# Kernel optimization log

Hardware: AMD Instinct MI355X
Metric: run time of the kernel (lower is better)

Reference implementation:

```python
import math
import jax
import jax.numpy as jnp
from jax import lax

D_MODEL = 2048
BATCH = 2
SEQ = 4096
DEPTH = 4
DEC_BATCH = 32
DEC_SEQ = 4
PAST_LEN = 16384

N_BRANCH = 4
BRANCH_WIDTH = D_MODEL // 2
GLA_HEADS = 4
GLA_QK = BRANCH_WIDTH // 2
GLA_V = BRANCH_WIDTH
GLA_DK = GLA_QK // GLA_HEADS
GLA_DV = GLA_V // GLA_HEADS
GLA_GATE_RANK = 16
GLA_TAU = 16.0
GLA_CHUNK = 64
SWA_HEAD_DIM = 64
SWA_Q_HEADS = BRANCH_WIDTH // SWA_HEAD_DIM
SWA_KV_HEADS = 2
WINDOW = 128
SWA_BLOCK = 128
RWKV_HEAD = 64
RWKV_HEADS = BRANCH_WIDTH // RWKV_HEAD
RWKV_DECAY_RANK = 64
RWKV_A_RANK = 64
RWKV_GATE_RANK = 128
RWKV_SIZES = (BRANCH_WIDTH, BRANCH_WIDTH, BRANCH_WIDTH, RWKV_DECAY_RANK, RWKV_A_RANK, RWKV_GATE_RANK)
RWKV_COLS = 3 * BRANCH_WIDTH + RWKV_DECAY_RANK + RWKV_A_RANK + RWKV_GATE_RANK
MEM_TOKENS = 256
MEM_HEADS = 4
MEM_HEAD_DIM = BRANCH_WIDTH // MEM_HEADS
D_FF = -(-8 * D_MODEL // (3 * 256)) * 256
DEEPNORM_ALPHA = (2 * DEPTH) ** 0.25
DEEPNORM_BETA = (8 * DEPTH) ** -0.25
NEG = -1e30
IN_SIZES = (GLA_QK, GLA_QK, GLA_V, GLA_V, GLA_GATE_RANK,
            SWA_Q_HEADS * SWA_HEAD_DIM, SWA_KV_HEADS * SWA_HEAD_DIM, SWA_KV_HEADS * SWA_HEAD_DIM,
            RWKV_COLS, MEM_HEADS * MEM_HEAD_DIM, N_BRANCH * D_MODEL)


def _split(u, sizes):
    pts, acc = [], 0
    for s in sizes[:-1]:
        acc += s
        pts.append(acc)
    return jnp.split(u, pts, axis=-1)


def _heads(t, h):
    return t.reshape(t.shape[:-1] + (h, t.shape[-1] // h))


def layer_norm(x, g, b, eps=1e-5):
    xf = x.astype(jnp.float32)
    mu = xf.mean(-1, keepdims=True)
    var = jnp.mean(jnp.square(xf - mu), -1, keepdims=True)
    return ((xf - mu) * lax.rsqrt(var + eps) * g + b).astype(x.dtype)


def head_norm(o, g, b, eps):
    of = o.astype(jnp.float32)
    mu = of.mean(-1, keepdims=True)
    var = jnp.mean(jnp.square(of - mu), -1, keepdims=True)
    n = (of - mu) * lax.rsqrt(var + eps)
    return n.reshape(o.shape[:-2] + (-1,)) * g + b


def alibi_slopes():
    return 2.0 ** (-8.0 * jnp.arange(1, SWA_Q_HEADS + 1, dtype=jnp.float32) / SWA_Q_HEADS)


def sink_softmax(s, sink):
    m = jnp.maximum(s.max(-1, keepdims=True), sink)
    p = jnp.exp(s - m)
    return p / (p.sum(-1, keepdims=True) + jnp.exp(sink - m))


def gla_chunked(q, k, v, log_a, s0):
    B, L, H, _ = q.shape
    C = math.gcd(GLA_CHUNK, L)
    n = L // C

    def to_chunks(t):
        return t.reshape(B, n, C, H, t.shape[-1]).transpose(1, 0, 3, 2, 4)

    causal = jnp.tril(jnp.ones((C, C), dtype=bool))

    def step(S, inp):
        qi, ki, vi, ai = inp
        b = jnp.cumsum(ai, axis=-2)
        q_dec = qi * jnp.exp(b)
        att = jnp.einsum('bhtk,bhsk->bhts', q_dec, ki * jnp.exp(-b))
        att = jnp.where(causal, att, 0.0)
        o = jnp.einsum('bhts,bhsv->bhtv', att, vi) + jnp.einsum('bhtk,bhkv->bhtv', q_dec, S)
        b_last = b[:, :, -1:, :]
        S = (jnp.exp(b_last[:, :, 0, :])[..., None] * S
             + jnp.einsum('bhsk,bhsv->bhkv', ki * jnp.exp(b_last - b), vi))
        return S, o

    S, o = lax.scan(step, s0, (to_chunks(q), to_chunks(k), to_chunks(v), to_chunks(log_a)))
    return o.transpose(1, 0, 3, 2, 4).reshape(B, L, H, v.shape[-1]), S


def swa_banded(q, k, v, sinks):
    B, L, HQ, D = q.shape
    KV = k.shape[2]
    G = HQ // KV
    T = SWA_BLOCK
    nb = L // T
    qb = q.reshape(B, nb, T, KV, G, D)

    def with_prev(t):
        tb = t.reshape(B, nb, T, KV, D)
        prev = jnp.concatenate([jnp.zeros_like(tb[:, :1]), tb[:, :-1]], axis=1)
        return jnp.concatenate([prev, tb], axis=2)

    k2, v2 = with_prev(k), with_prev(v)
    s = jnp.einsum('bntkgd,bnskd->bnkgts', qb, k2).astype(jnp.float32) * SWA_HEAD_DIM ** -0.5
    dist = T + jnp.arange(T)[:, None] - jnp.arange(2 * T)[None, :]
    valid = (dist >= 0) & (dist <= WINDOW)
    valid = valid[None] & ((jnp.arange(nb) > 0)[:, None, None] | (jnp.arange(2 * T) >= T)[None, None, :])
    slopes = alibi_slopes().reshape(KV, G, 1, 1)
    s = jnp.where(valid[None, :, None, None], s - slopes * dist, NEG)
    p = sink_softmax(s, sinks.astype(jnp.float32).reshape(KV, G, 1, 1))
    o = jnp.einsum('bnkgts,bnskd->bntkgd', p.astype(v.dtype), v2)
    return o.reshape(B, L, HQ, D)


def swa_with_buffer(q, k, v, kbuf, vbuf, sinks):
    B, L, HQ, D = q.shape
    KV = k.shape[2]
    G = HQ // KV
    W = kbuf.shape[1]
    kc = jnp.concatenate([kbuf.astype(k.dtype), k], axis=1)
    vc = jnp.concatenate([vbuf.astype(v.dtype), v], axis=1)
    s = jnp.einsum('btkgd,bskd->bkgts', q.reshape(B, L, KV, G, D), kc).astype(jnp.float32) * SWA_HEAD_DIM ** -0.5
    dist = W + jnp.arange(L)[:, None] - jnp.arange(W + L)[None, :]
    valid = (dist >= 0) & (dist <= WINDOW)
    slopes = alibi_slopes().reshape(KV, G, 1, 1)
    s = jnp.where(valid, s - slopes * dist, NEG)
    p = sink_softmax(s, sinks.astype(jnp.float32).reshape(KV, G, 1, 1))
    o = jnp.einsum('bkgts,bskd->btkgd', p.astype(v.dtype), vc).reshape(B, L, HQ, D)
    return o, kc[:, L:], vc[:, L:]


def rwkv7_scan(r, w, k, v, kk, a, s0):
    def step(S, inp):
        rt, wt, kt, vt, kkt, at = inp
        S = (S * wt[:, :, None, :]
             - jnp.einsum('bhvk,bhk->bhv', S, kkt)[..., None] * (kkt * at)[:, :, None, :]
             + vt[..., None] * kt[:, :, None, :])
        return S, jnp.einsum('bhvk,bhk->bhv', S, rt)

    xs = tuple(t.transpose(1, 0, 2, 3) for t in (r, w, k, v, kk, a))
    S, y = lax.scan(step, s0, xs)
    return y.transpose(1, 0, 2, 3), S


def rwkv7_branch(ru, prev, s0, p):
    B, L, _ = ru.shape
    f32 = jnp.float32
    shifted = jnp.concatenate([prev.astype(ru.dtype), ru[:, :-1]], axis=1)
    xm = (ru + (shifted - ru) * p['rwkv_mu']).astype(f32)
    r, k, v, wd, ad, gd = _split(xm, RWKV_SIZES)
    log_w = -jax.nn.softplus(-(p['rwkv_w0'] + jnp.tanh(wd) @ p['rwkv_w2'])) - 0.5
    decay = jnp.exp(-jnp.exp(log_w))
    a = jax.nn.sigmoid(p['rwkv_a0'] + ad @ p['rwkv_a2'])
    g = jax.nn.sigmoid(gd) @ p['rwkv_g2']
    kk = _heads(k * p['rwkv_k_k'], RWKV_HEADS)
    kk = kk / jnp.maximum(jnp.sqrt(jnp.sum(kk * kk, axis=-1, keepdims=True)), 1e-12)
    k = k * (1.0 + (a - 1.0) * p['rwkv_k_a'])
    rh, kh, vh, ah, wh = (_heads(t, RWKV_HEADS) for t in (r, k, v, a, decay))
    y, S = rwkv7_scan(rh, wh, kh, vh, kk, ah, s0.astype(f32))
    y = head_norm(y, p['rwkv_ln_g'], p['rwkv_ln_b'], 64e-5)
    bonus = (jnp.sum(rh * kh * p['rwkv_r_k'], axis=-1, keepdims=True) * vh).reshape(B, L, BRANCH_WIDTH)
    out = (y + bonus) * g
    return out.astype(ru.dtype), S.astype(s0.dtype), ru[:, -1:]


def mem_attend(q, mk, mv):
    s = jnp.einsum('bthd,bmhd->bhtm', q, mk.astype(q.dtype)).astype(jnp.float32) * MEM_HEAD_DIM ** -0.5
    pr = jax.nn.softmax(s, axis=-1)
    return jnp.einsum('bhtm,bmhd->bthd', pr.astype(q.dtype), mv.astype(q.dtype))


def trunk_layer(h, p, mem_k, mem_v, gla_s0, rwkv_s0, rwkv_prev, swa_kbuf, swa_vbuf):
    B, L, _ = h.shape
    f32 = jnp.float32
    u = h @ p['w_in']
    gq, gk, gv, gr, ga, sq, sk, sv, ru, mq, gpre = _split(u, IN_SIZES)

    log_a = jax.nn.log_sigmoid((ga @ p['gla_a_up'] + p['gla_a_b']).astype(f32)) / GLA_TAU
    o_a, gla_s = gla_chunked(_heads(gq, GLA_HEADS).astype(f32) * GLA_DK ** -0.5,
                             _heads(gk, GLA_HEADS).astype(f32),
                             _heads(gv, GLA_HEADS).astype(f32),
                             _heads(log_a, GLA_HEADS), gla_s0.astype(f32))
    o_a = (head_norm(o_a, p['gla_norm_g'], p['gla_norm_b'], 1e-5) * jax.nn.silu(gr.astype(f32))).astype(h.dtype)

    q_b = _heads(sq, SWA_Q_HEADS)
    k_b = _heads(sk, SWA_KV_HEADS)
    v_b = _heads(sv, SWA_KV_HEADS)
    if swa_kbuf is None:
        o_b = swa_banded(q_b, k_b, v_b, p['swa_sinks'])
        new_kbuf, new_vbuf = k_b[:, L - WINDOW:], v_b[:, L - WINDOW:]
    else:
        o_b, new_kbuf, new_vbuf = swa_with_buffer(q_b, k_b, v_b, swa_kbuf, swa_vbuf, p['swa_sinks'])
    o_b = o_b.reshape(B, L, BRANCH_WIDTH).astype(h.dtype)

    o_c, rwkv_s, rwkv_last = rwkv7_branch(ru, rwkv_prev, rwkv_s0, p)

    o_m = mem_attend(_heads(mq, MEM_HEADS), mem_k, mem_v).reshape(B, L, BRANCH_WIDTH).astype(h.dtype)

    branches = jnp.stack([o_a, o_b, o_c.astype(h.dtype), o_m], axis=2)
    gate = jax.nn.sigmoid(gpre.reshape(B, L, N_BRANCH, D_MODEL) + p['gate_b'])
    merged = jnp.einsum('btnd,btnd->btd', gate, jnp.einsum('btnw,nwd->btnd', branches, p['w_branch']))
    x = layer_norm(DEEPNORM_ALPHA * h + merged @ p['w_out'], p['ln1_g'], p['ln1_b'])

    gg, uu = jnp.split(x @ p['w_gu'], 2, axis=-1)
    x = layer_norm(DEEPNORM_ALPHA * x + (jax.nn.silu(gg) * uu) @ p['w_down'], p['ln2_g'], p['ln2_b'])
    return x, new_kbuf, new_vbuf, gla_s, rwkv_s, rwkv_last


def setup_inputs(seed: int = 0) -> dict:
    key = jax.random.key(seed)
# ... rest of the reference not shown
```

## Files before the change

### kernel.hip

```cpp
#include <hip/hip_runtime.h>
#include <cstdio>
#include <cstdint>
#include <cstring>

#define LAS __attribute__((address_space(3)))
typedef unsigned short bf16_t;
typedef short bf16x8 __attribute__((ext_vector_type(8)));
typedef float f32x4 __attribute__((ext_vector_type(4)));
typedef float f32x2 __attribute__((ext_vector_type(2)));
typedef unsigned u32x4 __attribute__((ext_vector_type(4)));
typedef unsigned u32x2 __attribute__((ext_vector_type(2)));

constexpr int DM = 2048, NL = 4;
constexpr int PB = 2, PS = 4096, MP = PB * PS;
constexpr int SB = 32, SS = 4, MS = SB * SS;
constexpr int MT = MP + MS;
constexpr int MPAD = 8448;
constexpr int NIN = 16912, NINP = 17152;
constexpr int U_GQ = 0, U_GK = 512, U_GV = 1024, U_GR = 2048, U_GA = 3072, U_SQ = 3328, U_SK = 4352, U_SV = 4480, U_RU = 4608, U_MQ = 7936, U_GP = 8960;
constexpr int RWC = 3328, BW = 1024, DFF = 5632, MEMT = 256;
constexpr float ALPHA = 1.681792830507429f;

constexpr size_t O_YP = 0;
constexpr size_t O_YS = O_YP + (size_t)MP * DM;
// ... 14 lines not shown

constexpr size_t al256(size_t x) { return (x + 255) & ~(size_t)255; }
constexpr size_t WS_CTL = 0;
constexpr size_t WS_WIN = 65536;
constexpr size_t WS_WMEM = WS_WIN + (size_t)NL * NINP * DM * 2;
constexpr size_t WS_WBR = WS_WMEM + (size_t)NL * DM * DM * 2;
constexpr size_t WS_WOUT = WS_WBR + (size_t)NL * 4 * DM * BW * 2;
constexpr size_t WS_WGU = WS_WOUT + (size_t)NL * DM * DM * 2;
constexpr size_t WS_WDN = WS_WGU + (size_t)NL * 2 * DFF * DM * 2;
constexpr size_t WS_HF = WS_WDN + (size_t)NL * DM * DFF * 2;
constexpr size_t WS_HB = WS_HF + (size_t)MPAD * DM * 4;
constexpr size_t WS_U = WS_HB + (size_t)MPAD * DM * 2;
constexpr size_t WS_BR = WS_U + (size_t)MPAD * NINP * 2;
constexpr size_t WS_MG = WS_BR + (size_t)4 * MPAD * BW * 2;
constexpr size_t WS_MGB = WS_MG + (size_t)MPAD * DM * 4;
constexpr size_t WS_Y = WS_MGB + (size_t)MPAD * DM * 2;
constexpr size_t WS_X1F = WS_Y + (size_t)MPAD * DM * 4;
constexpr size_t WS_X1B = WS_X1F + (size_t)MPAD * DM * 4;
constexpr size_t WS_ACT = WS_X1B + (size_t)MPAD * DM * 2;
constexpr size_t WS_MEMB = WS_ACT + (size_t)MPAD * DFF * 2;
constexpr size_t WS_MKB = WS_MEMB + (size_t)512 * DM * 2;
constexpr size_t WS_MVT = WS_MKB + (size_t)NL * 512 * 1024 * 2;
constexpr size_t WS_SC = WS_MVT + (size_t)NL * 8 * 256 * 256 * 2;
constexpr size_t WS_PB = WS_SC + (size_t)8 * 4096 * 256 * 4;
constexpr size_t WS_RW = WS_PB + (size_t)8 * 4096 * 256 * 2;
constexpr size_t RW_ARR = (size_t)MPAD * BW * 4;
constexpr int GL_NCH = 512 + 128;
constexpr size_t WS_GLQD = WS_RW + 8 * RW_ARR;
constexpr size_t WS_GLKH = WS_GLQD + (size_t)GL_NCH * 8192 * 2;
constexpr size_t WS_GLE = WS_GLKH + (size_t)GL_NCH * 8192 * 2;
constexpr size_t WS_GLVT = WS_GLE + (size_t)GL_NCH * 4096 * 2;
constexpr size_t WS_GLGC = WS_GLVT + (size_t)GL_NCH * 16384 * 2;
constexpr int RB_NCH = PB * 16 * 256 + SB * 16;
constexpr int RB_EL = 9216;
constexpr int RB_QP = 4608, RB_KHP = 5760, RB_VT = 7296, RB_EP = 8832;
constexpr size_t WS_RB = WS_GLGC + (size_t)GL_NCH * 128 * 4;
constexpr size_t WS_RAW = WS_RB + (size_t)RB_NCH * RB_EL * 2;
constexpr size_t WS_LRW = WS_RAW + (size_t)2 * MPAD * BW * 2;
constexpr size_t WS_END = WS_LRW + (size_t)NL * 16 * 64 * 256 * 2;

__device__ __forceinline__ float bf2f(bf16_t b) { return __uint_as_float(((unsigned)b) << 16); }
typedef __bf16 bf16v2_t __attribute__((ext_vector_type(2)));
__device__ __forceinline__ unsigned pk2(float lo, float hi) { const f32x2 v = {lo, hi}; return __builtin_bit_cast(unsigned, __builtin_convertvector(v, bf16v2_t)); }
__device__ __forceinline__ bf16_t f2bf(float f) { return (bf16_t)(pk2(f, 0.f) & 0xffffu); }
__device__ __forceinline__ f32x4 ld4bf(const bf16_t* p) { const u32x2 w = *(const u32x2*)p; return (f32x4){__uint_as_float(w.x << 16), __uint_as_float(w.x & 0xffff0000u), __uint_as_float(w.y << 16), __uint_as_float(w.y & 0xffff0000u)}; }
__device__ __forceinline__ float wave_sum(float v) {
#pragma unroll
    for (int o = 32; o > 0; o >>= 1) v += __shfl_xor(v, o, 64);
    return v;
}
__device__ __forceinline__ float wave_max(float v) {
#pragma unroll
    for (int o = 32; o > 0; o >>= 1) v = fmaxf(v, __shfl_xor(v, o, 64));
    return v;
}
__device__ __forceinline__ float sigmoidf_(float x) { return __builtin_amdgcn_rcpf(1.0f + __expf(-x)); }
__device__ __forceinline__ void unpack8(const u32x4 w, float (&x)[8]) {
    x[0] = __uint_as_float(w.x << 16); x[1] = __uint_as_float(w.x & 0xffff0000u); x[2] = __uint_as_float(w.y << 16); x[3] = __uint_as_float(w.y & 0xffff0000u);
    x[4] = __uint_as_float(w.z << 16); x[5] = __uint_as_float(w.z & 0xffff0000u); x[6] = __uint_as_float(w.w << 16); x[7] = __uint_as_float(w.w & 0xffff0000u);
}
__device__ __forceinline__ float softplusf_(float x) { return fmaxf(x, 0.f) + log1pf(__expf(-fabsf(x))); }
__device__ __forceinline__ float softplus_fast(float x) { return fmaxf(x, 0.f) + __logf(1.0f + __expf(-fabsf(x))); }
__device__ __forceinline__ float tanh_fast(float x) { return 1.0f - 2.0f * __builtin_amdgcn_rcpf(1.0f + __expf(2.0f * x)); }

namespace pg8 {
constexpr int BM = 256, BK = 64, HALF = 128, HTB = HALF * BK * 2, STAGE_BYTES = 8 * HTB, NXCD = 8, WGM = 8;
__host__ __device__ __forceinline__ int lds_byte(int r, int c) { const int st = (r >> 4) * 2 + (c >> 5), rr = r & 15, cc = c & 31, ob = rr * 64 + cc * 2; return st * 1024 + (ob ^ (((ob >> 9) & 1) << 5)); }
__host__ __device__ __forceinline__ void stage_rc(int b, int& R, int& C) { const int st = b / 1024, sb = b % 1024, swz = sb ^ (((sb >> 9) & 1) << 5); R = (st >> 1) * 16 + swz / 64; C = (st & 1) * 32 + (swz % 64) / 2; }
// ... 1188 lines not shown
                  d2 = mma16(x4[0], x4[2], d2); d2 = mma16(x4[1], x4[3], d2);
                  d1 = mma16(bmp, fF, z4);
              } else {
#pragma unroll
                  for (int j = 0; j < 4; ++j) dx[j] = mma16(bmp, x4[j], z4);
              }
#pragma unroll
              for (int i = 0; i < 2; ++i) { const int cob = hf * 2 + i; const float gc = GC_l[s4 * 64 + cob * 16 + r]; f32x4 dm[4];
#pragma unroll
                  for (int j = 0; j < 4; ++j) dm[j] = mma16(pp[j], bhm[i], z4);
#pragma unroll
                  for (int cp = 0; cp < 2; ++cp) { float o8[8];
#pragma unroll
                      for (int e2 = 0; e2 < 2; ++e2) { const int cib = cp * 2 + e2;
#pragma unroll
                          for (int jj = 0; jj < 4; ++jj) o8[e2 * 4 + jj] = ((cib == cob && q * 4 + jj == r) ? gc : 0.f) - dm[cib][jj]; }
                      *(u32x4*)(blob + (cob * 16 + r) * 72 + 32 * cp + 8 * q) = (u32x4){pk2(o8[0], o8[1]), pk2(o8[2], o8[3]), pk2(o8[4], o8[5]), pk2(o8[6], o8[7])}; } }
              if (hf == 0) {
#pragma unroll
                  for (int cp = 0; cp < 2; ++cp) {
                      const u32x2 qa = *(const LAS u32x2*)(Q_l + (s4 * 16 + r) * 72 + (cp * 2) * 16 + q * 4), qb = *(const LAS u32x2*)(Q_l + (s4 * 16 + r) * 72 + (cp * 2 + 1) * 16 + q * 4);
                      const f32x4 da = dx[cp * 2], db = dx[cp * 2 + 1];
                      *(u32x4*)(blob + RB_QP + r * 72 + 32 * cp + 8 * q) = (u32x4){
                          pk2(__uint_as_float(qa.x << 16) - da[0], __uint_as_float(qa.x & 0xffff0000u) - da[1]), pk2(__uint_as_float(qa.y << 16) - da[2], __uint_as_float(qa.y & 0xffff0000u) - da[3]),
                          pk2(__uint_as_float(qb.x << 16) - db[0], __uint_as_float(qb.x & 0xffff0000u) - db[1]), pk2(__uint_as_float(qb.y << 16) - db[2], __uint_as_float(qb.y & 0xffff0000u) - db[3])}; }
                  float o4[4];
#pragma unroll
                  for (int jj = 0; jj < 4; ++jj) o4[jj] = ((q * 4 + jj <= r) ? d2[jj] : 0.f) - d1[jj];
                  u32x2 o; o.x = pk2(o4[0], o4[1]); o.y = pk2(o4[2], o4[3]); *(u32x2*)(blob + RB_EP + r * 24 + q * 4) = o;
              } else {
#pragma unroll
                  for (int cb = 0; cb < 4; ++cb) { const u32x2 kv = *(const LAS u32x2*)(KhT_l + (cb * 16 + r) * 72 + s4 * 16 + q * 4); const f32x4 d = dx[cb];
                      u32x2 o; o.x = pk2(__uint_as_float(kv.x << 16) - d[0], __uint_as_float(kv.x & 0xffff0000u) - d[1]); o.y = pk2(__uint_as_float(kv.y << 16) - d[2], __uint_as_float(kv.y & 0xffff0000u) - d[3]);
                      *(u32x2*)(blob + RB_KHP + (cb * 16 + r) * 24 + q * 4) = o; }
              } } }
          for (int idx = tid; idx < nsub * 128; idx += 512) { const int s4 = idx >> 7, cc = (idx >> 1) & 63, hf = idx & 1;
              *(u32x4*)(RB + (size_t)(chunk0 + s4) * RB_EL + RB_VT + cc * 24 + hf * 8) = *(const LAS u32x4*)(VT_l + cc * 72 + s4 * 16 + hf * 8); } }
        __syncthreads();
        }
    }
}

__device__ __forceinline__ void ph_rwkv_scan_naive(const Ctx& c, const float* __restrict__ RW, const float* __restrict__ s0, const float* __restrict__ lng, const float* __restrict__ lnb, bf16_t* __restrict__ OB,
                                                   float* __restrict__ outP, float* __restrict__ outS) {
    const float* R = RW; const float* WD = RW + (size_t)MPAD * BW; const float* K2 = WD + (size_t)MPAD * BW; const float* V = K2 + (size_t)MPAD * BW; const float* KK = V + (size_t)MPAD * BW;
    const float* BV = KK + (size_t)MPAD * BW; const float* G = BV + (size_t)MPAD * BW; const float* BON = G + (size_t)MPAD * BW;
    const int lane = c.lane;
    for (int it = 0;; ++it) {
        const int u = (it * 8 + c.wave) * c.G + c.bid;
        if (u >= (PB + SB) * 16) break;
        const int sq = u >> 4, h = u & 15;
        int row0, L; seq_info(sq, row0, L);
        float S[64];
        if (sq >= PB) { const float* p = s0 + (((size_t)(sq - PB) * 16 + h) * 64 + lane) * 64;
#pragma unroll
            for (int j = 0; j < 64; ++j) S[j] = p[j]; }
        else {
#pragma unroll
            for (int j = 0; j < 64; ++j) S[j] = 0.f; }
        const float lg = lng[h * 64 + lane], lb = lnb[h * 64 + lane];
        for (int t = 0; t < L; ++t) {
            const size_t base = (size_t)(row0 + t) * BW + h * 64; const float v = V[base + lane];
            float d = 0.f;
#pragma unroll
            for (int j = 0; j < 64; ++j) d += S[j] * KK[base + j];
            float y = 0.f;
#pragma unroll
            for (int j = 0; j < 64; ++j) { S[j] = S[j] * WD[base + j] - d * BV[base + j] + v * K2[base + j]; y += S[j] * R[base + j]; }
            const float mean = wave_sum(y) * (1.0f / 64.0f), dy = y - mean, var = wave_sum(dy * dy) * (1.0f / 64.0f);
            const float yn = dy * rsqrtf(var + 64e-5f) * lg + lb;
// ... 28 lines not shown
            *(LAS f32x4*)(dst_ + t * 384 + slot * 64 + c4 * 4) = *(const f32x4*)(RW + (size_t)arr * MPAD * BW + (size_t)(row0 + t0_ + t) * BW + h * 64 + c4 * 4); } } while (0)
        RW_STAGE(0);
        for (int bi = 0; bi < nb; ++bi) {
            __syncthreads();
            if (bi + 1 < nb) RW_STAGE(bi + 1);
            const int t0 = bi * 16, nT = (L - t0) < 16 ? (L - t0) : 16; const LAS float* src = opb + (bi & 1) * 16 * 384;
            for (int tt = 0; tt < nT; ++tt) {
                const LAS float* b = src + tt * 384 + cg * 8;
                const f32x4 w0 = *(const LAS f32x4*)(b), w1 = *(const LAS f32x4*)(b + 4), k0 = *(const LAS f32x4*)(b + 64), k1 = *(const LAS f32x4*)(b + 68);
                const f32x4 b0 = *(const LAS f32x4*)(b + 128), b1 = *(const LAS f32x4*)(b + 132), q0 = *(const LAS f32x4*)(b + 192), q1 = *(const LAS f32x4*)(b + 196);
                const f32x4 r0 = *(const LAS f32x4*)(b + 256), r1 = *(const LAS f32x4*)(b + 260); const float v = src[tt * 384 + 320 + vrow];
                float d = (S[0] * k0[0] + S[1] * k0[1]) + (S[2] * k0[2] + S[3] * k0[3]) + (S[4] * k1[0] + S[5] * k1[1]) + (S[6] * k1[2] + S[7] * k1[3]);
                d += __shfl_xor(d, 1, 64); d += __shfl_xor(d, 2, 64); d += __shfl_xor(d, 4, 64);
                float y = 0.f;
#pragma unroll
                for (int j = 0; j < 4; ++j) { S[j] = S[j] * w0[j] - d * b0[j] + v * q0[j]; y += S[j] * r0[j]; S[4 + j] = S[4 + j] * w1[j] - d * b1[j] + v * q1[j]; y += S[4 + j] * r1[j]; }
                y += __shfl_xor(y, 1, 64); y += __shfl_xor(y, 2, 64); y += __shfl_xor(y, 4, 64);
                if (cg == 0) yb[tt * 64 + vrow] = y;
            }
            __syncthreads();
            for (int tt = w; tt < nT; tt += 8) {
                const float y = yb[tt * 64 + lane]; const float mean = wave_sum(y) * (1.0f / 64.0f), dy = y - mean, var = wave_sum(dy * dy) * (1.0f / 64.0f);
                const float yn = dy * rsqrtf(var + 64e-5f) * lg + lb; const size_t o = (size_t)(row0 + t0 + tt) * BW + h * 64 + lane;
                OB[o] = f2bf((yn + BON[o]) * G[o]);
            }
        }
#undef RW_STAGE
        float* op = (sq < PB ? outP + (((size_t)sq * 16 + h) * 64 + vrow) * 64 : outS + (((size_t)(sq - PB) * 16 + h) * 64 + vrow) * 64) + cg * 8;
#pragma unroll
        for (int j = 0; j < 8; ++j) op[j] = S[j];
        __syncthreads();
    }
}
constexpr int RS_SLOTS = 8, RS_SLOT_B = RB_EL * 2;
__device__ __forceinline__ void ph_rwkv_seq(const Ctx& c, int boff, const bf16_t* __restrict__ RB, const float* __restrict__ s0, float* __restrict__ outP, float* __restrict__ outS, bf16_t* __restrict__ OB) {
    const int lane = c.lane, r = lane & 15, q = lane >> 4, w = c.wave;
    LAS unsigned char* ring = c.lds;
    const int side = c.bid < 32 ? c.bid : c.bid - 64, nside = c.G - 64;
    for (int u = (c.bid >= boff && c.bid < boff + 32) ? c.bid - boff : ((c.bid < 32 || c.bid >= 96) ? 32 + side : (PB + SB) * 16); u < (PB + SB) * 16; u = u < 32 ? (PB + SB) * 16 : u + nside) {
        const int sq = u >> 4, h = u & 15;
        int nch, ch0, row0, ntok; const float* sp = nullptr; float* op;
        if (sq < PB) { nch = 256; ch0 = (sq * 16 + h) * 256; row0 = sq * PS; ntok = 16; op = outP + (size_t)(sq * 16 + h) * 4096; }
        else { nch = 1; ch0 = PB * 16 * 256 + (sq - PB) * 16 + h; row0 = MP + (sq - PB) * SS; ntok = SS; sp = s0 + (size_t)((sq - PB) * 16 + h) * 4096; op = outS + (size_t)((sq - PB) * 16 + h) * 4096; }
        if (w >= 4) {
            const int lw = w - 4, p0 = lw < 2 ? lw * 5 : 10 + (lw - 2) * 4, np = lw < 2 ? 5 : 4;
#define RS_ISSUE(ci_) do { const int cc_ = (ci_) < nch ? (ci_) : nch - 1; const char* g_ = (const char*)(RB + (size_t)(ch0 + cc_) * RB_EL) + p0 * 1024 + lane * 16; \
            LAS unsigned char* d_ = ring + ((ci_) % RS_SLOTS) * RS_SLOT_B + p0 * 1024; \
            _Pragma("unroll") for (int p_ = 0; p_ < 5; ++p_) if (p_ < np) __builtin_amdgcn_global_load_lds((const unsigned*)(g_ + p_ * 1024), (LAS unsigned*)(d_ + p_ * 1024), 16, 0, 0); } while (0)
            for (int ci = 0; ci < RS_SLOTS - 1; ++ci) RS_ISSUE(ci);
            if (lw < 2) asm volatile("s_waitcnt vmcnt(30)" ::: "memory"); else asm volatile("s_waitcnt vmcnt(24)" ::: "memory");
            __builtin_amdgcn_s_barrier();
            for (int ci = 0; ci < nch; ++ci) {
                RS_ISSUE(ci + RS_SLOTS - 1);
                if (lw < 2) asm volatile("s_waitcnt vmcnt(30)" ::: "memory"); else asm volatile("s_waitcnt vmcnt(24)" ::: "memory");
                __builtin_amdgcn_s_barrier();
            }
#undef RS_ISSUE
            asm volatile("s_waitcnt vmcnt(0)" ::: "memory");
        } else {
            const int vb = w; f32x4 acc[4];
#pragma unroll
            for (int kb = 0; kb < 4; ++kb) acc[kb] = sp ? *(const f32x4*)(sp + (size_t)(vb * 16 + r) * 64 + kb * 16 + q * 4) : (f32x4){0.f, 0.f, 0.f, 0.f};
            const bf16x8 zfrag = (bf16x8){0, 0, 0, 0, 0, 0, 0, 0};
            __builtin_amdgcn_s_barrier();
            for (int ci = 0; ci < nch; ++ci) {
                const LAS bf16_t* blob = (const LAS bf16_t*)(ring + (ci % RS_SLOTS) * RS_SLOT_B);
                bf16x8 mf[4][2], khf[4], qpf[2];
#pragma unroll
                for (int kb = 0; kb < 4; ++kb) { mf[kb][0] = *(const LAS bf16x8*)(blob + (kb * 16 + r) * 72 + q * 8); mf[kb][1] = *(const LAS bf16x8*)(blob + (kb * 16 + r) * 72 + 32 + q * 8);
                    khf[kb] = q < 2 ? *(const LAS bf16x8*)(blob + RB_KHP + (kb * 16 + r) * 24 + q * 8) : zfrag; }
                qpf[0] = *(const LAS bf16x8*)(blob + RB_QP + r * 72 + q * 8); qpf[1] = *(const LAS bf16x8*)(blob + RB_QP + r * 72 + 32 + q * 8);
                const bf16x8 vt = q < 2 ? *(const LAS bf16x8*)(blob + RB_VT + (vb * 16 + r) * 24 + q * 8) : zfrag;
                const bf16x8 ep = q < 2 ? *(const LAS bf16x8*)(blob + RB_EP + r * 24 + q * 8) : zfrag;
                const bf16x8 t0 = pack_acc(acc[0], acc[1]), t1 = pack_acc(acc[2], acc[3]);
                __builtin_amdgcn_sched_barrier(0);
#pragma unroll
                for (int kb = 0; kb < 4; ++kb) acc[kb] = mma16(mf[kb][0], t0, (f32x4){0.f, 0.f, 0.f, 0.f});
#pragma unroll
                for (int kb = 0; kb < 4; ++kb) acc[kb] = mma16(mf[kb][1], t1, acc[kb]);
#pragma unroll
                for (int kb = 0; kb < 4; ++kb) acc[kb] = mma16(khf[kb], vt, acc[kb]);
                f32x4 y = mma16(t0, qpf[0], (f32x4){0.f, 0.f, 0.f, 0.f}); y = mma16(t1, qpf[1], y); y = mma16(vt, ep, y);
                if (r < ntok) { u32x2 o; o.x = pk2(y[0], y[1]); o.y = pk2(y[2], y[3]); *(u32x2*)(OB + (size_t)(row0 + ci * 16 + r) * BW + h * 64 + vb * 16 + q * 4) = o; }
                asm volatile("s_waitcnt lgkmcnt(0)" ::: "memory");
                __builtin_amdgcn_s_barrier();
            }
#pragma unroll
            for (int kb = 0; kb < 4; ++kb) *(f32x4*)(op + (size_t)(vb * 16 + r) * 64 + kb * 16 + q * 4) = acc[kb];
        }
        __syncthreads();
    }
}
__device__ __forceinline__ void ph_rwkv_fin(const Ctx& c, const float* __restrict__ RW, const float* __restrict__ lng, const float* __restrict__ lnb, const bf16_t* __restrict__ RAW, bf16_t* __restrict__ OB) {
    const int lane = c.lane; const bf16_t* G = (const bf16_t*)(RW + 6 * (size_t)MPAD * BW); const bf16_t* BON = (const bf16_t*)(RW + 7 * (size_t)MPAD * BW);
    for (int i = c.bid * 8 + c.wave; i < MT * 2; i += c.G * 8) {
        const int row = i >> 1, cc = (i & 1) * 512 + lane * 8; const size_t o = (size_t)row * BW + cc;
        float x[8], bo[8], gt[8]; unpack8(*(const u32x4*)(RAW + o), x); unpack8(*(const u32x4*)(BON + o), bo); unpack8(*(const u32x4*)(G + o), gt);
        float s = 0.f;
#pragma unroll
        for (int j = 0; j < 8; ++j) s += x[j];
        s += __shfl_xor(s, 1, 64); s += __shfl_xor(s, 2, 64); s += __shfl_xor(s, 4, 64);
        const float mean = s * (1.0f / 64.0f); float qq = 0.f;
#pragma unroll
        for (int j = 0; j < 8; ++j) { const float d = x[j] - mean; qq += d * d; }
        qq += __shfl_xor(qq, 1, 64); qq += __shfl_xor(qq, 2, 64); qq += __shfl_xor(qq, 4, 64);
        const float rstd = rsqrtf(qq * (1.0f / 64.0f) + 64e-5f);
        const f32x4 g0 = *(const f32x4*)(lng + cc), g1 = *(const f32x4*)(lng + cc + 4), b0 = *(const f32x4*)(lnb + cc), b1 = *(const f32x4*)(lnb + cc + 4); float ov[8];
#pragma unroll
        for (int j = 0; j < 8; ++j) ov[j] = ((x[j] - mean) * rstd * (j < 4 ? g0[j] : g1[j - 4]) + (j < 4 ? b0[j] : b1[j - 4]) + bo[j]) * gt[j];
        *(u32x4*)(OB + o) = (u32x4){pk2(ov[0], ov[1]), pk2(ov[2], ov[3]), pk2(ov[4], ov[5]), pk2(ov[6], ov[7])};
    }
}

__device__ __forceinline__ void ph_memattn_sample(const Ctx& c, int boff, const bf16_t* __restrict__ U, const float* __restrict__ mk, const float* __restrict__ mv, bf16_t* __restrict__ OB) {
    LAS float* ps = (LAS float*)c.lds;
    LAS float* pT = ps + 1024;
    LAS float* red = pT + 1024;
    const int tid = c.tid, lane = c.lane, r = lane & 15, q = lane >> 4, w = c.wave;
    for (int u = (c.bid - boff + c.G) % c.G; u < SB * 4; u += c.G) {
        const int sq = u >> 2, h = u & 3;
        bf16x8 qf[8];
#pragma unroll
        for (int ks = 0; ks < 8; ++ks) { u32x4 raw = (u32x4){0u, 0u, 0u, 0u};
            if (r < 4) raw = *(const u32x4*)(U + (size_t)(MP + sq * SS + r) * NINP + U_MQ + h * 256 + ks * 32 + q * 8);
            qf[ks] = __builtin_bit_cast(bf16x8, raw); }
        { f32x4 ka[2][8], kb2[2][8];
#pragma unroll
          for (int mt = 0; mt < 2; ++mt) { const float* kr = mk + (((size_t)sq * MEMT + (w * 2 + mt) * 16 + r) * 4 + h) * 256 + q * 8;
#pragma unroll
            for (int ks = 0; ks < 8; ++ks) { ka[mt][ks] = *(const f32x4*)(kr + ks * 32); kb2[mt][ks] = *(const f32x4*)(kr + ks * 32 + 4); } }
          __builtin_amdgcn_sched_barrier(0);
#pragma unroll
          for (int mt = 0; mt < 2; ++mt) { f32x4 d = (f32x4){0.f, 0.f, 0.f, 0.f};
#pragma unroll
            for (int ks = 0; ks < 8; ++ks) { u32x4 p; p.x = pk2(ka[mt][ks][0], ka[mt][ks][1]); p.y = pk2(ka[mt][ks][2], ka[mt][ks][3]); p.z = pk2(kb2[mt][ks][0], kb2[mt][ks][1]); p.w = pk2(kb2[mt][ks][2], kb2[mt][ks][3]);
                d = mma16(__builtin_bit_cast(bf16x8, p), qf[ks], d); }
            if (r < 4) *(LAS f32x4*)(ps + r * 256 + (w * 2 + mt) * 16 + q * 4) = d * 0.0625f; } }
        __syncthreads();
        if (w < 4) { LAS float* pr = ps + w * 256; float x[4]; float mx = -3.0e38f;
#pragma unroll
            for (int j = 0; j < 4; ++j) { x[j] = pr[lane + 64 * j]; mx = fmaxf(mx, x[j]); }
            mx = wave_max(mx); float s = 0.f;
#pragma unroll
            for (int j = 0; j < 4; ++j) { x[j] = __expf(x[j] - mx); s += x[j]; }
            const float inv = 1.0f / wave_sum(s);
#pragma unroll
            for (int j = 0; j < 4; ++j) pT[(lane + 64 * j) * 4 + w] = x[j] * inv; }
        __syncthreads();
        { const int vq = tid & 63, ms = w; f32x4 o[4];
#pragma unroll
          for (int t = 0; t < 4; ++t) o[t] = (f32x4){0.f, 0.f, 0.f, 0.f};
          const float* vr = mv + (((size_t)sq * MEMT + ms * 32) * 4 + h) * 256 + vq * 4;
#pragma unroll 1
          for (int m0 = 0; m0 < 32; m0 += 16) { f32x4 vv[16];
#pragma unroll
              for (int m = 0; m < 16; ++m) vv[m] = *(const f32x4*)(vr + (size_t)(m0 + m) * 1024);
#pragma unroll
              for (int m = 0; m < 16; ++m) { const f32x4 p = *(const LAS f32x4*)(pT + (ms * 32 + m0 + m) * 4);
#pragma unroll
                  for (int t = 0; t < 4; ++t) o[t] += vv[m] * p[t]; } }
#pragma unroll
          for (int t = 0; t < 4; ++t) *(LAS f32x4*)(red + (ms * 4 + t) * 256 + vq * 4) = o[t]; }
        __syncthreads();
        { const int t = tid >> 7, v2 = (tid & 127) * 2; float a0 = 0.f, a1 = 0.f;
#pragma unroll
          for (int sl = 0; sl < 8; ++sl) { const f32x2 x = *(const LAS f32x2*)(red + (sl * 4 + t) * 256 + v2); a0 += x[0]; a1 += x[1]; }
          *(unsigned*)(OB + (size_t)(MP + sq * SS + t) * BW + h * 256 + v2) = pk2(a0, a1); }
        __syncthreads();
    }
}

template <int K, int LDA, int LDB> __device__ __forceinline__ void skinny_pair(const Ctx& c, const bf16_t* __restrict__ A, const bf16_t* __restrict__ B0, const bf16_t* __restrict__ B1, f32x4 (&out)[2], int rot) {
    LAS f32x4* red = (LAS f32x4*)c.lds;
    const int lane = c.lane, r = lane & 15, q = lane >> 4, w = c.wave;
    constexpr int KS = K / 8;
    const bf16_t* ap = A + (size_t)r * LDA + w * KS + q * 8; const bf16_t* b0 = B0 + (size_t)r * LDB + w * KS + q * 8; const bf16_t* b1 = B1 + (size_t)r * LDB + w * KS + q * 8;
    f32x4 acc[2][8];
#pragma unroll
    for (int n = 0; n < 2; ++n)
#pragma unroll
        for (int m = 0; m < 8; ++m) acc[n][m] = (f32x4){0.f, 0.f, 0.f, 0.f};
    int kk = (int)((unsigned)rot % (unsigned)(KS / 32));
#pragma unroll 2
    for (int it = 0; it < KS / 32; ++it) { const int ks = kk; kk = kk + 1 == KS / 32 ? 0 : kk + 1;
        const bf16x8 f0 = *(const bf16x8*)(b0 + ks * 32), f1 = *(const bf16x8*)(b1 + ks * 32); bf16x8 af[8];
#pragma unroll
        for (int m = 0; m < 8; ++m) af[m] = *(const bf16x8*)(ap + (size_t)(m * 16) * LDA + ks * 32);
        __builtin_amdgcn_sched_barrier(0);
#pragma unroll
        for (int m = 0; m < 8; ++m) { acc[0][m] = mma16(f0, af[m], acc[0][m]); acc[1][m] = mma16(f1, af[m], acc[1][m]); } }
    __syncthreads();
#pragma unroll
    for (int n = 0; n < 2; ++n)
#pragma unroll
        for (int m = 0; m < 8; ++m) red[(w * 16 + n * 8 + m) * 64 + lane] = acc[n][m];
    __syncthreads();
#pragma unroll
    for (int n = 0; n < 2; ++n) { f32x4 s = red[(n * 8 + w) * 64 + lane];
#pragma unroll
        for (int ww = 1; ww < 8; ++ww) s += red[(ww * 16 + n * 8 + w) * 64 + lane];
// ... 130 lines not shown
    { const Ctx c = fresh(c0); unsigned char* ws = WSP();
      ph_wprep(c, INP(28), (bf16_t*)(ws + WS_WMEM), DM, DM, DM, 0, NL, (size_t)DM * DM, (size_t)DM * DM);
      WPREP_WIN(c, 0);
      ph_lrw(c, INP(19), INP(21), INP(22), (bf16_t*)(ws + WS_LRW));
      ph_xprep(c, INP(0), INP(1), INP(2), (float*)nullptr, (bf16_t*)(ws + WS_HB), (bf16_t*)(ws + WS_MEMB)); }
    xcd_barrier(bar);
    if (c0.bid >= 64) { Ctx c = fresh(c0); c.bid -= 64; c.G -= 64; WPREP_REST(c, 0); }
    { const Ctx c = fresh(c0); unsigned char* ws = WSP(); float* out = OUTP();
      GemmMem g = mk_gemm<GemmMem>(c, (const bf16_t*)(ws + WS_MEMB), (const bf16_t*)(ws + WS_WMEM));
      pg8::EpiMem E; E.outK = out + O_MKP; E.outV = out + O_MVP; E.kb = (bf16_t*)(ws + WS_MKB); E.vt = (bf16_t*)(ws + WS_MVT); pg8::gemm_phase<GemmMem, pg8::EpiMem, true, true>(c.lds, c.tid, g, E); }

    for (int l = 0; l < NL; ++l) {
        { const Ctx c = fresh(c0); unsigned char* ws = WSP();
          GemmIn g = mk_gemm<GemmIn>(c, (const bf16_t*)(ws + WS_HB), (const bf16_t*)(ws + WS_WIN) + (size_t)l * NINP * DM);
          pg8::EpiBf16 E; E.O = (bf16_t*)(ws + WS_U); E.zs = 0; E.ldc = NINP; E.pad = 0; pg8::gemm_phase<GemmIn, pg8::EpiBf16, true, true>(c.lds, c.tid, g, E); }
        { const Ctx c = fresh(c0); unsigned char* ws = WSP(); ph_sk_in(c, c.G > 192 ? 96 : 0, c.G > 192 ? c.G - 96 : c.G, (const bf16_t*)(ws + WS_HB), (const bf16_t*)(ws + WS_WIN) + (size_t)l * NINP * DM, (bf16_t*)(ws + WS_U)); }
        xcd_barrier(bar);
        { const Ctx c = fresh(c0); unsigned char* ws = WSP(); float* out = OUTP(); const bf16_t* U = (const bf16_t*)(ws + WS_U); bf16_t* BR = (bf16_t*)(ws + WS_BR);
          (void)out; (void)BR;
          ph_gla_pre(c, U, INP(12) + (size_t)l * 16 * 512, INP(13) + (size_t)l * 512, (bf16_t*)(ws + WS_GLQD), (bf16_t*)(ws + WS_GLKH), (bf16_t*)(ws + WS_GLE), (bf16_t*)(ws + WS_GLVT), (float*)(ws + WS_GLGC)); }
        { const Ctx c = fresh(c0); unsigned char* ws = WSP();
          ph_rwkv_pre(c, (const bf16_t*)(ws + WS_U), INP(9) + (size_t)l * SB * RWC, INP(17) + (size_t)l * RWC, INP(18) + (size_t)l * BW, INP(19) + (size_t)l * 64 * BW, INP(20) + (size_t)l * BW, INP(21) + (size_t)l * 64 * BW,
                       INP(22) + (size_t)l * 128 * BW, INP(23) + (size_t)l * BW, INP(24) + (size_t)l * BW, INP(25) + (size_t)l * BW, (float*)(ws + WS_RW), (bf16_t*)(ws + WS_RB), (const bf16_t*)(ws + WS_LRW) + (size_t)l * 1024 * 256); }
        { const Ctx c = fresh(c0); unsigned char* ws = WSP(); ph_memattn_prompt(c, (const bf16_t*)(ws + WS_U), (const bf16_t*)(ws + WS_MKB) + (size_t)l * 512 * 1024, (const bf16_t*)(ws + WS_MVT) + (size_t)l * 8 * 65536, (bf16_t*)(ws + WS_BR) + (size_t)3 * MPAD * BW); }
        xcd_barrier(bar);
        { const Ctx c = fresh(c0); unsigned char* ws = WSP(); float* out = OUTP();
          ph_rwkv_seq(c, 64, (const bf16_t*)(ws + WS_RB), INP(8) + (size_t)l * SB * 16 * 4096, out + O_RWP + (size_t)l * PB * 16 * 4096, out + O_RWS + (size_t)l * SB * 16 * 4096,
                      (bf16_t*)(ws + WS_RAW) + (size_t)MPAD * BW); }
        { const Ctx c = fresh(c0); unsigned char* ws = WSP(); float* out = OUTP();
          ph_gla_seq(c, 32, (const bf16_t*)(ws + WS_GLQD), (const bf16_t*)(ws + WS_GLKH), (const bf16_t*)(ws + WS_GLE), (const bf16_t*)(ws + WS_GLVT), (const float*)(ws + WS_GLGC),
                     INP(7) + (size_t)l * SB * 4 * 32768, out + O_GLAP + (size_t)l * PB * 4 * 32768, out + O_GLAS + (size_t)l * SB * 4 * 32768, (bf16_t*)(ws + WS_RAW)); }
        if ((c0.bid < 32 || c0.bid >= 96) && c0.G > 96) {
        { Ctx c = fresh(c0); c.bid = c.bid < 32 ? c.bid : c.bid - 64; c.G = c.G - 64; unsigned char* ws = WSP(); ph_swa_prompt(c, (const bf16_t*)(ws + WS_U), INP(16) + (size_t)l * 16, (bf16_t*)(ws + WS_BR) + (size_t)MPAD * BW); }
        { Ctx c = fresh(c0); c.bid = c.bid < 32 ? c.bid : c.bid - 64; c.G = c.G - 64;
          unsigned char* ws = WSP();
          ph_swa_sample(c, (const bf16_t*)(ws + WS_U), INP(3) + (size_t)l * SB * 16384, INP(4) + (size_t)l * SB * 16384, INP(16) + (size_t)l * 16, (bf16_t*)(ws + WS_BR) + (size_t)MPAD * BW); }
        { Ctx c = fresh(c0); c.bid = c.bid < 32 ? c.bid : c.bid - 64; c.G = c.G - 64; unsigned char* ws = WSP();
          ph_memattn_sample(c, 64, (const bf16_t*)(ws + WS_U), INP(5) + (size_t)l * SB * MEMT * 1024, INP(6) + (size_t)l * SB * MEMT * 1024, (bf16_t*)(ws + WS_BR) + (size_t)3 * MPAD * BW); }
        { Ctx c = fresh(c0); c.bid = c.bid < 32 ? c.bid : c.bid - 64; c.G = c.G - 64; unsigned char* ws = WSP();
          ph_copy_outs(c, (const bf16_t*)(ws + WS_U), INP(3) + (size_t)l * SB * 16384, INP(4) + (size_t)l * SB * 16384, OUTP(), l); }
        }
        if (l + 1 < NL) { const Ctx c = fresh(c0); unsigned char* ws = WSP(); const int L = l + 1;
          ph_wprep_dyn(c, (unsigned*)(ws + WS_CTL + 16384) + 64 * L,
                       INP(10) + (size_t)L * DM * NIN, INP(29) + (size_t)L * 4 * BW * DM, INP(30) + (size_t)L * DM * DM, INP(33) + (size_t)L * DM * 2 * DFF, INP(34) + (size_t)L * DFF * DM,
                       (bf16_t*)(ws + WS_WIN) + (size_t)L * NINP * DM, (bf16_t*)(ws + WS_WBR) + (size_t)L * 4 * DM * BW, (bf16_t*)(ws + WS_WOUT) + (size_t)L * DM * DM,
                       (bf16_t*)(ws + WS_WGU) + (size_t)L * 2 * DFF * DM, (bf16_t*)(ws + WS_WDN) + (size_t)L * DM * DFF); }
        xcd_barrier(bar);
        { const Ctx c = fresh(c0); unsigned char* ws = WSP(); ph_rwkv_fin(c, (const float*)(ws + WS_RW), INP(26) + (size_t)l * BW, INP(27) + (size_t)l * BW, (const bf16_t*)(ws + WS_RAW) + (size_t)MPAD * BW, (bf16_t*)(ws + WS_BR) + (size_t)2 * MPAD * BW); }
        { const Ctx c = fresh(c0); unsigned char* ws = WSP(); ph_gla_fin(c, (const bf16_t*)(ws + WS_U), INP(14) + (size_t)l * BW, INP(15) + (size_t)l * BW, (const bf16_t*)(ws + WS_RAW), (bf16_t*)(ws + WS_BR)); }
        xcd_barrier(bar);
        { const Ctx c = fresh(c0); unsigned char* ws = WSP();
          GemmBranch g = mk_gemm<GemmBranch>(c, (const bf16_t*)(ws + WS_BR), (const bf16_t*)(ws + WS_WBR) + (size_t)l * 4 * DM * BW);
          pg8::EpiMerge E; E.MG = (float*)(ws + WS_MG); E.MGB = (bf16_t*)(ws + WS_MGB); E.U = (const bf16_t*)(ws + WS_U); E.gate_b = INP(11) + (size_t)l * 4 * DM; pg8::gemm_phase<GemmBranch, pg8::EpiMerge, true, true>(c.lds, c.tid, g, E); }
        { const Ctx c = fresh(c0); unsigned char* ws = WSP(); ph_sk_merge(c, 0, c.G, (const bf16_t*)(ws + WS_BR), (const bf16_t*)(ws + WS_WBR) + (size_t)l * 4 * DM * BW, (const bf16_t*)(ws + WS_U), INP(11) + (size_t)l * 4 * DM, (bf16_t*)(ws + WS_MGB)); }
        xcd_barrier(bar);
        { const Ctx c = fresh(c0); unsigned char* ws = WSP();
          GemmOut g = mk_gemm<GemmOut>(c, (const bf16_t*)(ws + WS_MGB), (const bf16_t*)(ws + WS_WOUT) + (size_t)l * DM * DM);
          pg8::EpiRes E; E.R = (const bf16_t*)(ws + WS_HB); E.Y = (bf16_t*)(ws + WS_Y); pg8::gemm_phase<GemmOut, pg8::EpiRes, true, true>(c.lds, c.tid, g, E); }
        { const Ctx c = fresh(c0); unsigned char* ws = WSP(); ph_sk_res<DM>(c, 0, c.G, (const bf16_t*)(ws + WS_MGB), (const bf16_t*)(ws + WS_WOUT) + (size_t)l * DM * DM, (const bf16_t*)(ws + WS_HB), (bf16_t*)(ws + WS_Y)); }
        xcd_barrier(bar);
        { const Ctx c = fresh(c0); unsigned char* ws = WSP(); ph_ln(c, (const bf16_t*)(ws + WS_Y), INP(31) + (size_t)l * DM, INP(32) + (size_t)l * DM, (float*)nullptr, (bf16_t*)(ws + WS_X1B), nullptr, MT, 0); }
        xcd_barrier(bar);
        { const Ctx c = fresh(c0); unsigned char* ws = WSP();
          GemmGU g = mk_gemm<GemmGU>(c, (const bf16_t*)(ws + WS_X1B), (const bf16_t*)(ws + WS_WGU) + (size_t)l * 2 * DFF * DM);
          pg8::EpiSwiGLU E; E.O = (bf16_t*)(ws + WS_ACT); pg8::gemm_phase<GemmGU, pg8::EpiSwiGLU, true, true>(c.lds, c.tid, g, E); }
        { const Ctx c = fresh(c0); unsigned char* ws = WSP(); ph_sk_gu(c, c.G > 192 ? 128 : 0, c.G > 192 ? c.G - 128 : c.G, (const bf16_t*)(ws + WS_X1B), (const bf16_t*)(ws + WS_WGU) + (size_t)l * 2 * DFF * DM, (bf16_t*)(ws + WS_ACT)); }
        xcd_barrier(bar);
// ... 30 lines not shown
```

Before: 7.522 ms.

## Compact RWKV chunk blob, deepen prefetch ring, restructure sample memory attention

The RWKV chunk blob drops padding in the KHP and VT regions (row stride 24 to 16 elements), which shrinks each chunk from 9216 to 8192 bf16. That lets the LDS ring hold 9 slots instead of 8, and the loader waves now issue a uniform 4 loads each. The sample memory-attention phase is rewritten so that one block handles two heads, with a simpler per-thread PV accumulation directly from fp32 values, which removes the transpose and cross-wave reduction passes. The SWA-sample block mapping is also rotated so it lands on different blocks. The extra ring slot raises LDS use, and the scalar PV loop may lose load vectorization.

```diff
diff --git a/kernel.hip b/kernel.hip
--- a/kernel.hip
+++ b/kernel.hip
@@ -70,8 +70,8 @@
 constexpr size_t WS_GLVT = WS_GLE + (size_t)GL_NCH * 4096 * 2;
 constexpr size_t WS_GLGC = WS_GLVT + (size_t)GL_NCH * 16384 * 2;
 constexpr int RB_NCH = PB * 16 * 256 + SB * 16;
-constexpr int RB_EL = 9216;
-constexpr int RB_QP = 4608, RB_KHP = 5760, RB_VT = 7296, RB_EP = 8832;
+constexpr int RB_EL = 8192;
+constexpr int RB_QP = 4608, RB_KHP = 5760, RB_VT = 6784, RB_EP = 7808;
 constexpr size_t WS_RB = WS_GLGC + (size_t)GL_NCH * 128 * 4;
 constexpr size_t WS_RAW = WS_RB + (size_t)RB_NCH * RB_EL * 2;
 constexpr size_t WS_LRW = WS_RAW + (size_t)2 * MPAD * BW * 2;
@@ -1326,10 +1326,10 @@
 #pragma unroll
                   for (int cb = 0; cb < 4; ++cb) { const u32x2 kv = *(const LAS u32x2*)(KhT_l + (cb * 16 + r) * 72 + s4 * 16 + q * 4); const f32x4 d = dx[cb];
                       u32x2 o; o.x = pk2(__uint_as_float(kv.x << 16) - d[0], __uint_as_float(kv.x & 0xffff0000u) - d[1]); o.y = pk2(__uint_as_float(kv.y << 16) - d[2], __uint_as_float(kv.y & 0xffff0000u) - d[3]);
-                      *(u32x2*)(blob + RB_KHP + (cb * 16 + r) * 24 + q * 4) = o; }
+                      *(u32x2*)(blob + RB_KHP + (cb * 16 + r) * 16 + q * 4) = o; }
               } } }
           for (int idx = tid; idx < nsub * 128; idx += 512) { const int s4 = idx >> 7, cc = (idx >> 1) & 63, hf = idx & 1;
-              *(u32x4*)(RB + (size_t)(chunk0 + s4) * RB_EL + RB_VT + cc * 24 + hf * 8) = *(const LAS u32x4*)(VT_l + cc * 72 + s4 * 16 + hf * 8); } }
+              *(u32x4*)(RB + (size_t)(chunk0 + s4) * RB_EL + RB_VT + cc * 16 + hf * 8) = *(const LAS u32x4*)(VT_l + cc * 72 + s4 * 16 + hf * 8); } }
         __syncthreads();
         }
     }
@@ -1424,7 +1424,7 @@
         __syncthreads();
     }
 }
-constexpr int RS_SLOTS = 8, RS_SLOT_B = RB_EL * 2;
+constexpr int RS_SLOTS = 9, RS_SLOT_B = RB_EL * 2;
 __device__ __forceinline__ void ph_rwkv_seq(const Ctx& c, int boff, const bf16_t* __restrict__ RB, const float* __restrict__ s0, float* __restrict__ outP, float* __restrict__ outS, bf16_t* __restrict__ OB) {
     const int lane = c.lane, r = lane & 15, q = lane >> 4, w = c.wave;
     LAS unsigned char* ring = c.lds;
@@ -1435,16 +1435,16 @@
         if (sq < PB) { nch = 256; ch0 = (sq * 16 + h) * 256; row0 = sq * PS; ntok = 16; op = outP + (size_t)(sq * 16 + h) * 4096; }
         else { nch = 1; ch0 = PB * 16 * 256 + (sq - PB) * 16 + h; row0 = MP + (sq - PB) * SS; ntok = SS; sp = s0 + (size_t)((sq - PB) * 16 + h) * 4096; op = outS + (size_t)((sq - PB) * 16 + h) * 4096; }
         if (w >= 4) {
-            const int lw = w - 4, p0 = lw < 2 ? lw * 5 : 10 + (lw - 2) * 4, np = lw < 2 ? 5 : 4;
+            const int lw = w - 4, p0 = lw * 4;
 #define RS_ISSUE(ci_) do { const int cc_ = (ci_) < nch ? (ci_) : nch - 1; const char* g_ = (const char*)(RB + (size_t)(ch0 + cc_) * RB_EL) + p0 * 1024 + lane * 16; \
             LAS unsigned char* d_ = ring + ((ci_) % RS_SLOTS) * RS_SLOT_B + p0 * 1024; \
-            _Pragma("unroll") for (int p_ = 0; p_ < 5; ++p_) if (p_ < np) __builtin_amdgcn_global_load_lds((const unsigned*)(g_ + p_ * 1024), (LAS unsigned*)(d_ + p_ * 1024), 16, 0, 0); } while (0)
+            _Pragma("unroll") for (int p_ = 0; p_ < 4; ++p_) __builtin_amdgcn_global_load_lds((const unsigned*)(g_ + p_ * 1024), (LAS unsigned*)(d_ + p_ * 1024), 16, 0, 0); } while (0)
             for (int ci = 0; ci < RS_SLOTS - 1; ++ci) RS_ISSUE(ci);
-            if (lw < 2) asm volatile("s_waitcnt vmcnt(30)" ::: "memory"); else asm volatile("s_waitcnt vmcnt(24)" ::: "memory");
+            asm volatile("s_waitcnt vmcnt(28)" ::: "memory");
             __builtin_amdgcn_s_barrier();
             for (int ci = 0; ci < nch; ++ci) {
                 RS_ISSUE(ci + RS_SLOTS - 1);
-                if (lw < 2) asm volatile("s_waitcnt vmcnt(30)" ::: "memory"); else asm volatile("s_waitcnt vmcnt(24)" ::: "memory");
+                asm volatile("s_waitcnt vmcnt(28)" ::: "memory");
                 __builtin_amdgcn_s_barrier();
             }
 #undef RS_ISSUE
@@ -1460,9 +1460,9 @@
                 bf16x8 mf[4][2], khf[4], qpf[2];
 #pragma unroll
                 for (int kb = 0; kb < 4; ++kb) { mf[kb][0] = *(const LAS bf16x8*)(blob + (kb * 16 + r) * 72 + q * 8); mf[kb][1] = *(const LAS bf16x8*)(blob + (kb * 16 + r) * 72 + 32 + q * 8);
-                    khf[kb] = q < 2 ? *(const LAS bf16x8*)(blob + RB_KHP + (kb * 16 + r) * 24 + q * 8) : zfrag; }
+                    khf[kb] = q < 2 ? *(const LAS bf16x8*)(blob + RB_KHP + (kb * 16 + r) * 16 + q * 8) : zfrag; }
                 qpf[0] = *(const LAS bf16x8*)(blob + RB_QP + r * 72 + q * 8); qpf[1] = *(const LAS bf16x8*)(blob + RB_QP + r * 72 + 32 + q * 8);
-                const bf16x8 vt = q < 2 ? *(const LAS bf16x8*)(blob + RB_VT + (vb * 16 + r) * 24 + q * 8) : zfrag;
+                const bf16x8 vt = q < 2 ? *(const LAS bf16x8*)(blob + RB_VT + (vb * 16 + r) * 16 + q * 8) : zfrag;
                 const bf16x8 ep = q < 2 ? *(const LAS bf16x8*)(blob + RB_EP + r * 24 + q * 8) : zfrag;
                 const bf16x8 t0 = pack_acc(acc[0], acc[1]), t1 = pack_acc(acc[2], acc[3]);
                 __builtin_amdgcn_sched_barrier(0);
@@ -1506,30 +1506,26 @@
 
 __device__ __forceinline__ void ph_memattn_sample(const Ctx& c, int boff, const bf16_t* __restrict__ U, const float* __restrict__ mk, const float* __restrict__ mv, bf16_t* __restrict__ OB) {
     LAS float* ps = (LAS float*)c.lds;
-    LAS float* pT = ps + 1024;
-    LAS float* red = pT + 1024;
-    const int tid = c.tid, lane = c.lane, r = lane & 15, q = lane >> 4, w = c.wave;
-    for (int u = (c.bid - boff + c.G) % c.G; u < SB * 4; u += c.G) {
-        const int sq = u >> 2, h = u & 3;
+    const int hh = c.tid >> 8, vt = c.tid & 255, lane = c.lane, r = lane & 15, q = lane >> 4, w4 = c.wave & 3;
+    for (int u = (c.bid - boff + c.G) % c.G; u < SB * 2; u += c.G) {
+        const int sq = u >> 1, h = (u & 1) * 2 + hh;
         bf16x8 qf[8];
 #pragma unroll
         for (int ks = 0; ks < 8; ++ks) { u32x4 raw = (u32x4){0u, 0u, 0u, 0u};
             if (r < 4) raw = *(const u32x4*)(U + (size_t)(MP + sq * SS + r) * NINP + U_MQ + h * 256 + ks * 32 + q * 8);
             qf[ks] = __builtin_bit_cast(bf16x8, raw); }
-        { f32x4 ka[2][8], kb2[2][8];
-#pragma unroll
-          for (int mt = 0; mt < 2; ++mt) { const float* kr = mk + (((size_t)sq * MEMT + (w * 2 + mt) * 16 + r) * 4 + h) * 256 + q * 8;
-#pragma unroll
-            for (int ks = 0; ks < 8; ++ks) { ka[mt][ks] = *(const f32x4*)(kr + ks * 32); kb2[mt][ks] = *(const f32x4*)(kr + ks * 32 + 4); } }
-          __builtin_amdgcn_sched_barrier(0);
-#pragma unroll
-          for (int mt = 0; mt < 2; ++mt) { f32x4 d = (f32x4){0.f, 0.f, 0.f, 0.f};
-#pragma unroll
-            for (int ks = 0; ks < 8; ++ks) { u32x4 p; p.x = pk2(ka[mt][ks][0], ka[mt][ks][1]); p.y = pk2(ka[mt][ks][2], ka[mt][ks][3]); p.z = pk2(kb2[mt][ks][0], kb2[mt][ks][1]); p.w = pk2(kb2[mt][ks][2], kb2[mt][ks][3]);
+#pragma unroll 1
+        for (int mt = 0; mt < 4; ++mt) { const float* kr = mk + (((size_t)sq * MEMT + (w4 * 4 + mt) * 16 + r) * 4 + h) * 256 + q * 8; f32x4 ka[8], kb2[8];
+#pragma unroll
+            for (int ks = 0; ks < 8; ++ks) { ka[ks] = *(const f32x4*)(kr + ks * 32); kb2[ks] = *(const f32x4*)(kr + ks * 32 + 4); }
+            __builtin_amdgcn_sched_barrier(0);
+            f32x4 d = (f32x4){0.f, 0.f, 0.f, 0.f};
+#pragma unroll
+            for (int ks = 0; ks < 8; ++ks) { u32x4 p; p.x = pk2(ka[ks][0], ka[ks][1]); p.y = pk2(ka[ks][2], ka[ks][3]); p.z = pk2(kb2[ks][0], kb2[ks][1]); p.w = pk2(kb2[ks][2], kb2[ks][3]);
                 d = mma16(__builtin_bit_cast(bf16x8, p), qf[ks], d); }
-            if (r < 4) *(LAS f32x4*)(ps + r * 256 + (w * 2 + mt) * 16 + q * 4) = d * 0.0625f; } }
-        __syncthreads();
-        if (w < 4) { LAS float* pr = ps + w * 256; float x[4]; float mx = -3.0e38f;
+            if (r < 4) *(LAS f32x4*)(ps + (hh * 4 + r) * 256 + (w4 * 4 + mt) * 16 + q * 4) = d * 0.0625f; }
+        __syncthreads();
+        { LAS float* pr = ps + c.wave * 256; float x[4]; float mx = -3.0e38f;
 #pragma unroll
             for (int j = 0; j < 4; ++j) { x[j] = pr[lane + 64 * j]; mx = fmaxf(mx, x[j]); }
             mx = wave_max(mx); float s = 0.f;
@@ -1537,27 +1533,15 @@
             for (int j = 0; j < 4; ++j) { x[j] = __expf(x[j] - mx); s += x[j]; }
             const float inv = 1.0f / wave_sum(s);
 #pragma unroll
-            for (int j = 0; j < 4; ++j) pT[(lane + 64 * j) * 4 + w] = x[j] * inv; }
-        __syncthreads();
-        { const int vq = tid & 63, ms = w; f32x4 o[4];
-#pragma unroll
-          for (int t = 0; t < 4; ++t) o[t] = (f32x4){0.f, 0.f, 0.f, 0.f};
-          const float* vr = mv + (((size_t)sq * MEMT + ms * 32) * 4 + h) * 256 + vq * 4;
-#pragma unroll 1
-          for (int m0 = 0; m0 < 32; m0 += 16) { f32x4 vv[16];
-#pragma unroll
-              for (int m = 0; m < 16; ++m) vv[m] = *(const f32x4*)(vr + (size_t)(m0 + m) * 1024);
-#pragma unroll
-              for (int m = 0; m < 16; ++m) { const f32x4 p = *(const LAS f32x4*)(pT + (ms * 32 + m0 + m) * 4);
-#pragma unroll
-                  for (int t = 0; t < 4; ++t) o[t] += vv[m] * p[t]; } }
-#pragma unroll
-          for (int t = 0; t < 4; ++t) *(LAS f32x4*)(red + (ms * 4 + t) * 256 + vq * 4) = o[t]; }
-        __syncthreads();
-        { const int t = tid >> 7, v2 = (tid & 127) * 2; float a0 = 0.f, a1 = 0.f;
-#pragma unroll
-          for (int sl = 0; sl < 8; ++sl) { const f32x2 x = *(const LAS f32x2*)(red + (sl * 4 + t) * 256 + v2); a0 += x[0]; a1 += x[1]; }
-          *(unsigned*)(OB + (size_t)(MP + sq * SS + t) * BW + h * 256 + v2) = pk2(a0, a1); }
+            for (int j = 0; j < 4; ++j) pr[lane + 64 * j] = x[j] * inv; }
+        __syncthreads();
+        { float o[4] = {0.f, 0.f, 0.f, 0.f}; const float* vr = mv + ((size_t)sq * MEMT * 4 + h) * 256 + vt;
+#pragma unroll 8
+            for (int m = 0; m < MEMT; ++m) { const float vv = vr[(size_t)m * 1024];
+#pragma unroll
+                for (int t = 0; t < 4; ++t) o[t] += ps[(hh * 4 + t) * 256 + m] * vv; }
+#pragma unroll
+            for (int t = 0; t < 4; ++t) OB[(size_t)(MP + sq * SS + t) * BW + h * 256 + vt] = f2bf(o[t]); }
         __syncthreads();
     }
 }
@@ -1754,7 +1738,7 @@
                      INP(7) + (size_t)l * SB * 4 * 32768, out + O_GLAP + (size_t)l * PB * 4 * 32768, out + O_GLAS + (size_t)l * SB * 4 * 32768, (bf16_t*)(ws + WS_RAW)); }
         if ((c0.bid < 32 || c0.bid >= 96) && c0.G > 96) {
         { Ctx c = fresh(c0); c.bid = c.bid < 32 ? c.bid : c.bid - 64; c.G = c.G - 64; unsigned char* ws = WSP(); ph_swa_prompt(c, (const bf16_t*)(ws + WS_U), INP(16) + (size_t)l * 16, (bf16_t*)(ws + WS_BR) + (size_t)MPAD * BW); }
-        { Ctx c = fresh(c0); c.bid = c.bid < 32 ? c.bid : c.bid - 64; c.G = c.G - 64;
+        { Ctx c = fresh(c0); c.bid = c.bid < 32 ? c.bid : c.bid - 64; c.G = c.G - 64; if (c.G > 128) c.bid = (c.bid + c.G - 128) % c.G;
           unsigned char* ws = WSP();
           ph_swa_sample(c, (const bf16_t*)(ws + WS_U), INP(3) + (size_t)l * SB * 16384, INP(4) + (size_t)l * SB * 16384, INP(16) + (size_t)l * 16, (bf16_t*)(ws + WS_BR) + (size_t)MPAD * BW); }
         { Ctx c = fresh(c0); c.bid = c.bid < 32 ? c.bid : c.bid - 64; c.G = c.G - 64; unsigned char* ws = WSP();
```

Measured after the change: 7.419 ms. No clear change (-1.4%).
